# Kernel optimization log

Measured on AMD Instinct MI355X. Metric: run time of the kernel, lower is better.

## Reference

```python
"""Hybrid streaming-encoder trunk (YOCO-style dual path): gMLP spatial-gating layers (mixer A) followed by
forgetting-attention layers (mixer B) that all read ONE shared K/V computed from the stream after the last A layer.
Every layer runs its token-mixer heads and 4 memory cross-attention heads in parallel from one combined input
projection, merged by concatenation into one output projection, then a causal depthwise-conv gated FFN.

Inputs:  x (BATCH, SEQ, D_MODEL), mem (BATCH, 256, D_MODEL), plus parameters.
Output:  (BATCH, SEQ, D_MODEL).
"""
import jax, jax.numpy as jnp
from jax import lax

D_MODEL = 1024
BATCH = 8
SEQ = 2048
DEPTH = 2

N_MEM = 256
HEAD_DIM = 64
MIX_WIDTH = D_MODEL
N_MEM_HEADS = 4
MEM_WIDTH = N_MEM_HEADS * HEAD_DIM
TOK_WIDTH = MIX_WIDTH - MEM_WIDTH
N_FOX_HEADS = TOK_WIDTH // HEAD_DIM
GMLP_BLOCK = 128
GMLP_GROUPS = 4
GMLP_GROUP_WIDTH = TOK_WIDTH // GMLP_GROUPS
D_FF = 2816
CONV_WIDTH = 3
Q_BLOCK = 128
N_A = DEPTH // 2
N_B = DEPTH - N_A
EPS = 1e-6


def rmsnorm(x, g):
    xf = x.astype(jnp.float32)
    y = xf * lax.rsqrt(jnp.mean(xf * xf, axis=-1, keepdims=True) + EPS)
    return (y * g.astype(jnp.float32)).astype(x.dtype)


def memory_attention(q_mem, mem, mem_norm, w_mem_kv):
    b, s = q_mem.shape[:2]
    kv = rmsnorm(mem, mem_norm) @ w_mem_kv
    k = kv[..., :MEM_WIDTH].reshape(b, N_MEM, N_MEM_HEADS, HEAD_DIM)
    v = kv[..., MEM_WIDTH:].reshape(b, N_MEM, N_MEM_HEADS, HEAD_DIM)
    q = q_mem.reshape(b, s, N_MEM_HEADS, HEAD_DIM)
    logits = jnp.einsum("bqhd,bkhd->bhqk", q, k).astype(jnp.float32) * (HEAD_DIM ** -0.5)
    p = jax.nn.softmax(logits, axis=-1).astype(v.dtype)
    o = jnp.einsum("bhqk,bkhd->bqhd", p, v)
    return o.reshape(b, s, MEM_WIDTH)


def gmlp_spatial_gating(u, v, v_norm, w_s, b_s):
    b, s, _ = v.shape
    n = s // GMLP_BLOCK
    vn = rmsnorm(v, v_norm).reshape(b, n, GMLP_BLOCK, GMLP_GROUPS, GMLP_GROUP_WIDTH)
    causal = jnp.tril(jnp.ones((GMLP_BLOCK, GMLP_BLOCK), dtype=bool))
    w = jnp.where(causal[None], w_s, jnp.zeros_like(w_s))
    mixed = jnp.einsum("gts,bnsgc->bntgc", w, vn) + b_s.T[None, None, :, :, None]
    return u * mixed.reshape(b, s, TOK_WIDTH)


def forgetting_attention(q, k, v, log_f_cum):
    s = q.shape[1]
    scale = HEAD_DIM ** -0.5
    c = jnp.transpose(log_f_cum, (0, 2, 1))
    outs = []
    for i in range(s // Q_BLOCK):
        q0, q1 = i * Q_BLOCK, (i + 1) * Q_BLOCK
        logits = jnp.einsum("bqhd,bkhd->bhqk", q[:, q0:q1], k[:, :q1]).astype(jnp.float32) * scale
        decay = c[:, :, q0:q1, None] - c[:, :, None, :q1]
        qpos = jnp.arange(q0, q1)[:, None]
        kpos = jnp.arange(q1)[None, :]
        logits = jnp.where(qpos >= kpos, logits + decay, -jnp.inf)
        p = jax.nn.softmax(logits, axis=-1).astype(v.dtype)
        outs.append(jnp.einsum("bhqk,bkhd->bqhd", p, v[:, :q1]))
    return jnp.concatenate(outs, axis=1)


def conv_ffn(x, w_in, conv_w, conv_b, w_out):
    s = x.shape[1]
    h = x @ w_in
    hp = jnp.pad(h, ((0, 0), (CONV_WIDTH - 1, 0), (0, 0)))
    hc = conv_b + conv_w[CONV_WIDTH - 1] * h
    for j in range(CONV_WIDTH - 1):
        hc = hc + conv_w[j] * hp[:, j:j + s]
    gate, up = hc[..., :D_FF], hc[..., D_FF:]
    return (jax.nn.silu(gate) * up) @ w_out


def setup_inputs(seed: int = 0) -> dict:
    key = jax.random.key(seed)
    ks = iter(jax.random.split(key, 64))

    def nrm(shape, scale):
        return jax.random.normal(next(ks), shape, jnp.float32) * scale

    def gain(shape):
        return 1.0 + nrm(shape, 0.05)

    D = D_MODEL
    inv = D ** -0.5
    inp = {}
    inp["x"] = nrm((BATCH, SEQ, D), 1.0)
    inp["mem"] = nrm((BATCH, N_MEM, D), 1.0)
    inp["a_norm1"] = gain((N_A, D))
    inp["a_w_in"] = nrm((N_A, D, 2 * TOK_WIDTH + MEM_WIDTH), inv)
    inp["a_v_norm"] = gain((N_A, TOK_WIDTH))
    inp["a_w_s"] = nrm((N_A, GMLP_GROUPS, GMLP_BLOCK, GMLP_BLOCK), 0.5 * GMLP_BLOCK ** -0.5)
    inp["a_b_s"] = 1.0 + nrm((N_A, GMLP_GROUPS, GMLP_BLOCK), 0.1)
    inp["a_mem_norm"] = gain((N_A, D))
    inp["a_w_mem_kv"] = nrm((N_A, D, 2 * MEM_WIDTH), inv)
    inp["a_w_out"] = nrm((N_A, MIX_WIDTH, D), MIX_WIDTH ** -0.5)
    inp["a_norm2"] = gain((N_A, D))
    inp["a_ffn_in"] = nrm((N_A, D, 2 * D_FF), inv)
    inp["a_ffn_conv"] = nrm((N_A, CONV_WIDTH, 2 * D_FF), CONV_WIDTH ** -0.5)
    inp["a_ffn_conv_b"] = nrm((N_A, 2 * D_FF), 0.02)
    inp["a_ffn_out"] = nrm((N_A, D_FF, D), D_FF ** -0.5)
    inp["kv_norm"] = gain((D,))
    inp["w_kv"] = nrm((D, 2 * TOK_WIDTH + N_FOX_HEADS), inv)
    inp["b_f"] = jax.random.uniform(next(ks), (N_FOX_HEADS,), jnp.float32, 1.0, 6.0)
    inp["b_norm1"] = gain((N_B, D))
    inp["b_w_q"] = nrm((N_B, D, TOK_WIDTH + MEM_WIDTH), inv)
    inp["b_mem_norm"] = gain((N_B, D))
    inp["b_w_mem_kv"] = nrm((N_B, D, 2 * MEM_WIDTH), inv)
    inp["b_w_out"] = nrm((N_B, MIX_WIDTH, D), MIX_WIDTH ** -0.5)
    inp["b_norm2"] = gain((N_B, D))
    inp["b_ffn_in"] = nrm((N_B, D, 2 * D_FF), inv)
    inp["b_ffn_conv"] = nrm((N_B, CONV_WIDTH, 2 * D_FF), CONV_WIDTH ** -0.5)
    inp["b_ffn_conv_b"] = nrm((N_B, 2 * D_FF), 0.02)
    inp["b_ffn_out"] = nrm((N_B, D_FF, D), D_FF ** -0.5)
    inp["final_norm"] = gain((D,))
    return inp


def reference(x, mem,
              a_norm1, a_w_in, a_v_norm, a_w_s, a_b_s, a_mem_norm, a_w_mem_kv, a_w_out,
              a_norm2, a_ffn_in, a_ffn_conv, a_ffn_conv_b, a_ffn_out,
              kv_norm, w_kv, b_f,
              b_norm1, b_w_q, b_mem_norm, b_w_mem_kv, b_w_out,
              b_norm2, b_ffn_in, b_ffn_conv, b_ffn_conv_b, b_ffn_out,
              final_norm):
    b, s, _ = x.shape
    k_sh = v_sh = log_f_cum = None
    for layer in range(DEPTH):
        if layer < N_A:
            i = layer
            h = rmsnorm(x, a_norm1[i])
            z = h @ a_w_in[i]
            u = jax.nn.gelu(z[..., :TOK_WIDTH])
            vv = jax.nn.gelu(z[..., TOK_WIDTH:2 * TOK_WIDTH])
            q_mem = z[..., 2 * TOK_WIDTH:]
            tok = gmlp_spatial_gating(u, vv, a_v_norm[i], a_w_s[i], a_b_s[i])
            mem_o = memory_attention(q_mem, mem, a_mem_norm[i], a_w_mem_kv[i])
            x = x + jnp.concatenate([tok, mem_o], axis=-1) @ a_w_out[i]
            x = x + conv_ffn(rmsnorm(x, a_norm2[i]), a_ffn_in[i], a_ffn_conv[i], a_ffn_conv_b[i], a_ffn_out[i])
            if layer == N_A - 1:
                kvf = rmsnorm(x, kv_norm) @ w_kv
                k_sh = kvf[..., :TOK_WIDTH].reshape(b, s, N_FOX_HEADS, HEAD_DIM)
                v_sh = kvf[..., TOK_WIDTH:2 * TOK_WIDTH].reshape(b, s, N_FOX_HEADS, HEAD_DIM)
                f_logit = kvf[..., 2 * TOK_WIDTH:].astype(jnp.float32) + b_f.astype(jnp.float32)
                log_f_cum = jnp.cumsum(jax.nn.log_sigmoid(f_logit), axis=1)
        else:
            j = layer - N_A
            h = rmsnorm(x, b_norm1[j])
            z = h @ b_w_q[j]
            q = z[..., :TOK_WIDTH].reshape(b, s, N_FOX_HEADS, HEAD_DIM)
            q_mem = z[..., TOK_WIDTH:]
            tok = forgetting_attention(q, k_sh, v_sh, log_f_cum).reshape(b, s, TOK_WIDTH)
            mem_o = memory_attention(q_mem, mem, b_mem_norm[j], b_w_mem_kv[j])
            x = x + jnp.concatenate([tok, mem_o], axis=-1) @ b_w_out[j]
            x = x + conv_ffn(rmsnorm(x, b_norm2[j]), b_ffn_in[j], b_ffn_conv[j], b_ffn_conv_b[j], b_ffn_out[j])
    return rmsnorm(x, final_norm)
```

## Files before the change

kernel.hip:

```cpp
#define MK_N_LAUNCHES 1
#include <hip/hip_runtime.h>
#include <hip/hip_bf16.h>
#include <cstdio>
#include <cstdint>
#include <cmath>

#define LAS __attribute__((address_space(3)))
#define GAS __attribute__((address_space(1)))
typedef unsigned short bf16_t;
typedef short bf16x8 __attribute__((ext_vector_type(8)));
typedef float f32x4 __attribute__((ext_vector_type(4)));
typedef float f32x2 __attribute__((ext_vector_type(2)));
typedef float f32x16 __attribute__((ext_vector_type(16)));
typedef unsigned u32x4 __attribute__((ext_vector_type(4)));
typedef unsigned u32x2 __attribute__((ext_vector_type(2)));
typedef short s16x4 __attribute__((ext_vector_type(4)));

constexpr int NB = 8, SEQ = 2048, D = 1024, M = NB * SEQ, NMEM = 256, MROWS = NB * NMEM;
constexpr int TOK = 768, MEMW = 256, DFF = 2816, NFOX = 12, ZW = 1792, KVW = 768;
constexpr float EPS = 1e-6f;
constexpr float LOG2E = 1.4426950408889634f;
constexpr float C2 = 0.125f * LOG2E;
constexpr int NWAVES = 8, NTHR = 512;

// ... 369 lines not shown
        for (int j = 0; j < 8; ++j) rsv[j] = rstd_of(ss4, T0 + j);
#pragma unroll
        for (int j = 0; j < 8; ++j) { const float r = rsv[j];
#pragma unroll
            for (int bj = 0; bj < 2; ++bj)
#pragma unroll
                for (int n = 0; n < 2; ++n) acc[j >> 2][bj][j & 3][n] *= r; }
        const int jc0 = u.pn * 128 + wc * 32 + 8 * fq;
        const int run = u.pm * 2 + wr;
        float* hrun = halo + (size_t)run * 4 * 5632 + u.pn * BM + wc * 32 + 8 * fq;
        unsigned pk[2][8][2];
#pragma unroll
        for (int n = 0; n < 2; ++n) {
            if (fr == 0) { *(f32x4*)(hrun + 4 * n) = acc[0][0][0][n]; *(f32x4*)(hrun + 5632 + 4 * n) = acc[0][0][1][n]; *(f32x4*)(hrun + HALF + 4 * n) = acc[0][1][0][n]; *(f32x4*)(hrun + 5632 + HALF + 4 * n) = acc[0][1][1][n]; }
            if (fr == 15) { *(f32x4*)(hrun + 2 * 5632 + 4 * n) = acc[1][0][2][n]; *(f32x4*)(hrun + 3 * 5632 + 4 * n) = acc[1][0][3][n]; *(f32x4*)(hrun + 2 * 5632 + HALF + 4 * n) = acc[1][1][2][n]; *(f32x4*)(hrun + 3 * 5632 + HALF + 4 * n) = acc[1][1][3][n]; }
        }
#pragma unroll
        for (int n = 0; n < 2; ++n) {
            const int cg = jc0 + 4 * n, cu = DFF + cg;
#pragma unroll
            for (int bj = 0; bj < 2; ++bj) {
                const int cc = bj ? cu : cg;
                const f32x4 w0 = *(const f32x4*)(cw + cc), w1 = *(const f32x4*)(cw + 5632 + cc), w2 = *(const f32x4*)(cw + 2 * 5632 + cc), bb = *(const f32x4*)(cb + cc);
                const f32x4 p1 = dpp_shr1(acc[1][bj][3][n]), p2 = dpp_shr1(acc[1][bj][2][n]);
#pragma unroll
                for (int j = 7; j >= 0; --j) {
                    const f32x4 h1 = j >= 1 ? acc[(j >= 1 ? j - 1 : 0) >> 2][bj][(j >= 1 ? j - 1 : 0) & 3][n] : p1;
                    const f32x4 h2 = j >= 2 ? acc[(j >= 2 ? j - 2 : 0) >> 2][bj][(j >= 2 ? j - 2 : 0) & 3][n] : (j == 1 ? p1 : p2);
                    acc[j >> 2][bj][j & 3][n] = bb + w2 * acc[j >> 2][bj][j & 3][n] + w1 * h1 + w0 * h2;
                }
            }
#pragma unroll
            for (int j = 0; j < 8; ++j) {
                const f32x4 cgv = acc[j >> 2][0][j & 3][n], cuv = acc[j >> 2][1][j & 3][n];
                f32x4 o;
#pragma unroll
                for (int e = 0; e < 4; ++e) o[e] = silu_f(cgv[e]) * cuv[e];
                pk[n][j][0] = pk2(o[0], o[1]); pk[n][j][1] = pk2(o[2], o[3]);
            }
        }
#pragma unroll
        for (int j = 0; j < 8; ++j) {
            u32x4 w; w.x = pk[0][j][0]; w.y = pk[0][j][1]; w.z = pk[1][j][0]; w.w = pk[1][j][1];
            *(u32x4*)(g + (size_t)(T0 + j) * DFF + jc0) = w;
        }
    }
};
}

__device__ __forceinline__ void fixup_panel(int pm, bf16_t* g, const float* halo, const float* cw, const float* cb) {
    for (int it = threadIdx.x; it < 4 * 704; it += NTHR) {
        const int rj = it / 704, grp = it % 704, run = 2 * pm + (rj >> 1), j = rj & 1;
        if ((run & 15) == 0) continue;
        const int col = grp * 4, q = col >> 7, i = col & 127, ng = q * 256 + i;
        const float* hc = halo + (size_t)run * 4 * 5632; const float* hp = halo + (size_t)(run - 1) * 4 * 5632;
        f32x4 r[2];
#pragma unroll
        for (int p = 0; p < 2; ++p) {
            const int nn = ng + 128 * p, cc = col + DFF * p;
            const f32x4 h0 = *(const f32x4*)(hc + nn), h1 = *(const f32x4*)(hc + 5632 + nn), p2 = *(const f32x4*)(hp + 2 * 5632 + nn), p3 = *(const f32x4*)(hp + 3 * 5632 + nn);
            const f32x4 w0 = *(const f32x4*)(cw + cc), w1 = *(const f32x4*)(cw + 5632 + cc), w2 = *(const f32x4*)(cw + 2 * 5632 + cc), bb = *(const f32x4*)(cb + cc);
            r[p] = (j == 0) ? (bb + w2 * h0 + w1 * p3 + w0 * p2) : (bb + w2 * h1 + w1 * h0 + w0 * p3);
        }
        u32x2 w; w.x = pk2(silu_f(r[0][0]) * r[1][0], silu_f(r[0][1]) * r[1][1]); w.y = pk2(silu_f(r[0][2]) * r[1][2], silu_f(r[0][3]) * r[1][3]);
        *(u32x2*)(g + (size_t)(run * 128 + j) * DFF + col) = w;
    }
    asm volatile("s_waitcnt vmcnt(0)" ::: "memory");
    __syncthreads();
}

__device__ __forceinline__ void final_phase(int vcu, int G, int wave, int lane, float* xf, const float* ss4, const float* gain) {
    const int gw = vcu * NWAVES + wave, NGW = G * NWAVES;
    f32x4 gv[4];
#pragma unroll
    for (int j = 0; j < 4; ++j) gv[j] = *(const f32x4*)(gain + 4 * lane + 256 * j);
    for (int m = gw; m < M; m += NGW) {
        const float rs = pg8::rstd_of(ss4, m);
        f32x4* xr = (f32x4*)(xf + (size_t)m * D) + lane;
#pragma unroll
        for (int j = 0; j < 4; ++j) { const f32x4 v = xr[64 * j]; xr[64 * j] = v * rs * gv[j]; }
    }
}

struct TJob { const float* W; int ldw; int K; int ncols_valid; const float* gain; bf16_t* dst; };
__device__ __forceinline__ void transpose_item(const float* W, int ldw, int K, int k0, int srccol0, int ncols_valid, const float* gain, float scale, bf16_t* dst, int drow0, LAS float* scr, int lane) {
    const int n = lane & 31; const bool ok = (srccol0 + n) < ncols_valid;
#pragma unroll 8
    for (int i = 0; i < 32; ++i) { const int kk = 2 * i + (lane >> 5);
        float v = ok ? W[(size_t)(k0 + kk) * ldw + srccol0 + n] : 0.f;
        if (gain) v *= gain[k0 + kk];
        scr[kk * 33 + n] = v * scale; }
    asm volatile("s_waitcnt lgkmcnt(0)" ::: "memory");
    const int c = lane & 7;
#pragma unroll
    for (int j = 0; j < 4; ++j) { const int nn = (lane >> 3) + 8 * j; const LAS float* s = scr + (8 * c) * 33 + nn;
        u32x4 o; o.x = pk2(s[0 * 33], s[1 * 33]); o.y = pk2(s[2 * 33], s[3 * 33]); o.z = pk2(s[4 * 33], s[5 * 33]); o.w = pk2(s[6 * 33], s[7 * 33]);
        *(u32x4*)(dst + (size_t)(drow0 + nn) * K + k0 + 8 * c) = o; }
    asm volatile("s_waitcnt lgkmcnt(0)" ::: "memory");
}
__device__ __forceinline__ float row_to_bf16(const float* xrow, bf16_t* orow, int lane) {
    const f32x4* xr = (const f32x4*)xrow + lane;
    f32x4 v[4]; float s = 0.f;
#pragma unroll
    for (int j = 0; j < 4; ++j) { v[j] = xr[64 * j]; s += (v[j][0] * v[j][0] + v[j][1] * v[j][1]) + (v[j][2] * v[j][2] + v[j][3] * v[j][3]); }
    u32x2* o8 = (u32x2*)orow + lane;
#pragma unroll
    for (int j = 0; j < 4; ++j) { u32x2 w; w.x = pk2(v[j][0], v[j][1]); w.y = pk2(v[j][2], v[j][3]); o8[64 * j] = w; }
    return wave_sum(s);
}

namespace attn_body {
using bf16 = __hip_bfloat16;
constexpr int NW = 8, QBLK = 32, QB = QBLK * NW, KVBLK = 64;
__device__ __forceinline__ int crow(int r, int hi) { return (r & 3) + 8 * (r >> 2) + 4 * hi; }
#define SBAR() __builtin_amdgcn_sched_barrier(0)
__device__ __forceinline__ void cmask(f32x16& p0, f32x16& p1, int jb, int qrel, int hi) {
    const float NEG = -INFINITY; int kb = 64 * jb + 4 * hi;
#pragma unroll
    for (int r = 0; r < 16; ++r) { int kv = kb + (r & 3) + 8 * (r >> 2); if (kv > qrel) p0[r] = NEG; if (kv + 32 > qrel) p1[r] = NEG; }
}
constexpr int NSLOT = 3, SLOTB = 8192;
constexpr int LDS_K = 0, LDS_V = NSLOT * SLOTB, LDS_WS = 2 * NSLOT * SLOTB, LDS_OST = LDS_WS + NW * 64 * 4, LDS_ATT = LDS_OST + NW * 4096;
constexpr int LDS_BIAS = LDS_ATT, LDS_WTOT = LDS_BIAS + 8192, ATTN_LDS_BYTES = LDS_WTOT + 64;
__device__ __forceinline__ void glds16(const void* gsrc, unsigned lds_dst) { unsigned keep;
    asm volatile("s_mov_b32 %0, m0\n\ts_mov_b32 m0, %2\n\ts_nop 0\n\tglobal_load_lds_dwordx4 %1, off\n\ts_mov_b32 m0, %0" : "=&s"(keep) : "v"(gsrc), "s"(lds_dst) : "memory"); }
#define WAIT_BAR(N) asm volatile("s_waitcnt vmcnt(" #N ") lgkmcnt(0)\n\ts_barrier" ::: "memory")
typedef __attribute__((address_space(3))) const char* lds_cptr;
typedef short v4i16_t __attribute__((ext_vector_type(4)));
__device__ __forceinline__ void kload8(bf16x8* kf, lds_cptr kp) {
    kf[0] = *(const LAS bf16x8*)(kp);        kf[1] = *(const LAS bf16x8*)(kp + 512);
    kf[2] = *(const LAS bf16x8*)(kp + 2048); kf[3] = *(const LAS bf16x8*)(kp + 2560);
    kf[4] = *(const LAS bf16x8*)(kp + 4096); kf[5] = *(const LAS bf16x8*)(kp + 4608);
    kf[6] = *(const LAS bf16x8*)(kp + 6144); kf[7] = *(const LAS bf16x8*)(kp + 6656);
}
__device__ __forceinline__ void kload2(bf16x8* kf, lds_cptr kp, int j) { kf[2 * j] = *(const LAS bf16x8*)(kp + j * 2048); kf[2 * j + 1] = *(const LAS bf16x8*)(kp + j * 2048 + 512); }
__device__ __forceinline__ s16x4 vtr(lds_cptr p) { return __builtin_bit_cast(s16x4, __builtin_amdgcn_ds_read_tr16_b64_v4i16((LAS v4i16_t*)p)); }
#define MX3(a, b, c) __builtin_fmaxf(__builtin_fmaxf((a), (b)), (c))
__device__ __forceinline__ float rowmax(const f32x16& p0, const f32x16& p1) {
    float a = MX3(p0[0], p0[1], p1[0]), b = MX3(p0[2], p0[3], p1[1]); a = MX3(a, p1[2], p1[3]);
#pragma unroll
    for (int r = 4; r < 16; r += 4) { a = MX3(a, p0[r], p0[r + 1]); b = MX3(b, p0[r + 2], p0[r + 3]); a = MX3(a, p1[r], p1[r + 1]); b = MX3(b, p1[r + 2], p1[r + 3]); }
    float m = __builtin_fmaxf(a, b); auto rr = __builtin_amdgcn_permlane32_swap(__float_as_uint(m), __float_as_uint(m), false, false);
    return __builtin_fmaxf(__uint_as_float(rr[0]), __uint_as_float(rr[1]));
}
__device__ __forceinline__ void pv(f32x16* o, int vb, bf16x8 pa0, bf16x8 pa1, bf16x8 pa2, bf16x8 pa3) {
#pragma unroll
    for (int d0 = 0; d0 < 2; ++d0) { s16x4 lo[4], hi[4];
#pragma unroll
        for (int ks = 0; ks < 4; ++ks) {
            asm volatile("ds_read_b64_tr_b16 %0,%1 offset:%c2" : "=&v"(lo[ks]) : "v"(vb), "i"(d0 * 4096 + ks * 1024) : "memory");
            asm volatile("ds_read_b64_tr_b16 %0,%1 offset:%c2" : "=&v"(hi[ks]) : "v"(vb), "i"(d0 * 4096 + ks * 1024 + 512) : "memory"); }
        asm volatile("s_waitcnt lgkmcnt(0)" ::: "memory"); SBAR();
#define PK(k) (bf16x8){lo[k][0], lo[k][1], lo[k][2], lo[k][3], hi[k][0], hi[k][1], hi[k][2], hi[k][3]}
        o[d0] = __builtin_amdgcn_mfma_f32_32x32x16_bf16(pa0, PK(0), o[d0], 0, 0, 0);
        o[d0] = __builtin_amdgcn_mfma_f32_32x32x16_bf16(pa1, PK(1), o[d0], 0, 0, 0);
        o[d0] = __builtin_amdgcn_mfma_f32_32x32x16_bf16(pa2, PK(2), o[d0], 0, 0, 0);
        o[d0] = __builtin_amdgcn_mfma_f32_32x32x16_bf16(pa3, PK(3), o[d0], 0, 0, 0);
#undef PK
    }
}

template <bool FOX, int THRL, int qp, int kp, int vp, int op>
__device__ __forceinline__ void attn_unit(const bf16* Q, const bf16* __restrict__ K, const bf16* __restrict__ V, bf16* O, int NT, char* shm) {
    int tid = threadIdx.x; asm volatile("" : "+v"(tid));
    const int lane = tid & 63, r32 = lane & 31, hi = lane >> 5; const int wid = __builtin_amdgcn_readfirstlane(tid >> 6);
    const bf16* Qw = Q + (long)(wid * QBLK) * qp;
    const unsigned lds0 = (unsigned)(uintptr_t)shm;
    float* wsf = (float*)(shm + LDS_WS) + wid * 64;
    const bf16* ksrc = K + (long)lane * kp + wid * 8;
    const bf16* vsrc = V + (long)(16 * (wid & 3) + (lane >> 2)) * vp + (wid >> 2) * 32 + (lane & 3) * 8;
    const unsigned kdst = lds0 + LDS_K + wid * 1024, vdst = lds0 + LDS_V + wid * 1024;
#define DMA_K(t, slot) glds16(ksrc + (long)(t) * KVBLK * kp, (unsigned)__builtin_amdgcn_readfirstlane(kdst + (slot)))
#define DMA_V(t, slot) glds16(vsrc + (long)(t) * KVBLK * vp, (unsigned)__builtin_amdgcn_readfirstlane(vdst + (slot)))
    const int vb0 = (int)(lds0 + LDS_V) + ((lane >> 4) & 1) * 32 + (lane & 3) * 8 + (4 * hi + ((lane & 15) >> 2)) * 64;
    const char* Kbase = shm + LDS_K; bf16x8 kf[8];
    const lds_cptr shm3 = (lds_cptr)shm; const lds_cptr kp0 = shm3 + LDS_K + hi * 1024 + r32 * 16; const lds_cptr vp0 = shm3 + LDS_V + ((lane >> 4) & 1) * 32 + (lane & 3) * 8 + (4 * hi + ((lane & 15) >> 2)) * 64;
    const LAS float* biasL = (const LAS float*)(shm3 + LDS_BIAS) + 4 * hi;
    DMA_K(0, 0); DMA_V(0, 0); DMA_K(1, SLOTB);
    bf16x8 qr[4];
#pragma unroll
    for (int d0 = 0; d0 < 4; ++d0) qr[d0] = *reinterpret_cast<const bf16x8*>(&Qw[(long)r32 * qp + d0 * 16 + hi * 8]);
    const int qrel = wid * QBLK + r32;
    float mhat = 0.f, l_reg = 0.f; f32x16 o[2]; o[0] = f32x16{}; o[1] = f32x16{};
    float sq = 0.f;
    if (FOX) sq = -((const LAS float*)(shm3 + LDS_BIAS))[(NT - 4) * KVBLK + qrel];
    bool resc = false;
#define CINIT(C0, C1, t) do { if (FOX) { const LAS float* bp_ = biasL + (t) * KVBLK; \
        _Pragma("unroll") for (int a_ = 0; a_ < 4; ++a_) { const f32x4 b0_ = *(const LAS f32x4*)(bp_ + 8 * a_), b1_ = *(const LAS f32x4*)(bp_ + 32 + 8 * a_); \
            _Pragma("unroll") for (int e_ = 0; e_ < 4; ++e_) { C0[4 * a_ + e_] = b0_[e_] + sq; C1[4 * a_ + e_] = b1_[e_] + sq; } } } \
      else { _Pragma("unroll") for (int r_ = 0; r_ < 16; ++r_) { C0[r_] = sq; C1[r_] = sq; } } } while (0)
#define DECIDE(C0, C1) do { float rm = rowmax(C0, C1); resc = false; \
// ... 175 lines not shown
        lds_ptr vbase = sh + (32 * ks + 4 * fq + (fr >> 2)) * GM_VSTRIDE + (fr & 3) * 8;
#pragma unroll
        for (int nb = 0; nb < 12; ++nb) {
            const s16x4 lo = __builtin_bit_cast(s16x4, __builtin_amdgcn_ds_read_tr16_b64_v4i16((LAS attn_body::v4i16_t*)(vbase + (nb >> 1) * 64 + (nb & 1) * 32)));
            const s16x4 hi = __builtin_bit_cast(s16x4, __builtin_amdgcn_ds_read_tr16_b64_v4i16((LAS attn_body::v4i16_t*)(vbase + 16 * GM_VSTRIDE + (nb >> 1) * 64 + (nb & 1) * 32)));
            const bf16x8 vfrag = (bf16x8){lo[0], lo[1], lo[2], lo[3], hi[0], hi[1], hi[2], hi[3]};
            acc[nb] = __builtin_amdgcn_mfma_f32_16x16x32_bf16(vfrag, wfrag, acc[nb], 0, 0, 0);
        }
    }
    const float bs = b_s[g * 128 + trow];
    const size_t rowoff = (size_t)(t0 + trow);
#pragma unroll
    for (int p = 0; p < 6; ++p) {
        const int c0 = 192 * g + 32 * p + 8 * fq;
        const f32x4 g0 = *(const f32x4*)(vgain + c0), g1 = *(const f32x4*)(vgain + c0 + 4);
        const u32x4 uu = *(const u32x4*)(z + rowoff * ZW + c0);
        f32x4 m0 = acc[2 * p] * g0 + bs, m1 = acc[2 * p + 1] * g1 + bs;
        u32x4 w; w.x = pk2(bf_lo(uu.x) * m0[0], bf_hi(uu.x) * m0[1]); w.y = pk2(bf_lo(uu.y) * m0[2], bf_hi(uu.y) * m0[3]);
        w.z = pk2(bf_lo(uu.z) * m1[0], bf_hi(uu.z) * m1[1]); w.w = pk2(bf_lo(uu.w) * m1[2], bf_hi(uu.w) * m1[3]);
        *(u32x4*)(mix + rowoff * D + c0) = w;
    }
    __syncthreads();
}

constexpr int N_PHASES = 12;
#ifndef MK_REP_PHASE
#define MK_REP_PHASE 0
#endif
#ifndef MK_DBG_PTR
#define MK_DBG_PTR nullptr
#endif
struct Args { const float* in[29]; float* out; unsigned char* ws; int ph_lo, ph_hi, rep, pad; };

__global__ void __launch_bounds__(NTHR, 2) mk_fwd(Args args) {
    extern __shared__ __attribute__((aligned(16))) unsigned char lds[];
    LAS unsigned char* L = (LAS unsigned char*)lds;
    volatile LAS unsigned* MISC = (volatile LAS unsigned*)(L + MISC_OFF);
    const int tid = threadIdx.x, lane = tid & 63, wave = __builtin_amdgcn_readfirstlane(tid >> 6);
    const int G = gridDim.x; const int bx = blockIdx.x; const int vcu = (G % 8 == 0) ? (bx % 8) * (G / 8) + bx / 8 : bx;
    unsigned char* ws = args.ws;
#define in args.in
#define xf args.out
#define P_BF(off) ((bf16_t*)(ws + (off)))
#define P_F32(off) ((float*)(ws + (off)))
#define Win P_BF(WS_WIN)
#define Wmem P_BF(WS_WMEM)
#define AWout P_BF(WS_AWOUT)
#define Affi P_BF(WS_AFFI)
#define Affo P_BF(WS_AFFO)
#define Kvq P_BF(WS_KVQ)
#define BWout P_BF(WS_BWOUT)
#define Bffi P_BF(WS_BFFI)
#define Bffo P_BF(WS_BFFO)
#define xb P_BF(WS_XB)
#define mix P_BF(WS_MIX)
#define memb P_BF(WS_MEMB)
#define memkv P_BF(WS_MEMKV)
#define qmem P_BF(WS_QMEM)
#define ss4 P_F32(WS_SS4)
#define memss P_F32(WS_MEMSS)
#define vssp P_F32(WS_VSSP)
#define lf P_F32(WS_LF)
#define halo P_F32(WS_HALO)
#define zb P_BF(WS_R1)
#define gb P_BF(WS_R1)
#define kb P_BF(WS_KB)
#define vb P_BF(WS_VB)
#define qb P_BF(WS_QB)
    if (tid < 64) ((LAS unsigned*)(L + MISC_OFF))[tid] = 0u;
    __syncthreads();
    const int lo = args.ph_lo, hi = args.ph_hi;
    const bool use_bar = (hi - lo) > 1;
    XcdBarrier bar; bar.bar = (unsigned*)(ws + WS_CTL) + 4096; bar.x = 0; bar.st = nullptr;
    if (use_bar) bar = xcd_barrier_post((unsigned*)(ws + WS_CTL) + 4096, MISC + 8);
#define IN(k) (lo <= (k) && (k) < hi)
#if MK_REP_PHASE
#define REPS(k) for (int rep_ = 0; rep_ < (IN(k) ? (((args.rep >> (k)) & 1) ? 2 : 1) : 0); ++rep_)
#else
#define REPS(k) if (IN(k))
#endif
#define SEAM(k) do { if (IN(k) && IN((k) + 1)) xcd_barrier(bar); } while (0)

    REPS(0) {
        LAS float* scr = (LAS float*)(L + wave * 16384);
        const int gw = vcu * NWAVES + wave, NGW = G * NWAVES;
        constexpr int I0 = 16 * 56, I1 = 16 * 32, I2 = 16 * 32, I3 = 16 * 176, I4 = 44 * 32, I5 = 16 * 88, I6 = 16 * 32, I7 = 16 * 176, I8 = 44 * 32;
        constexpr int NITEMS = I0 + I1 + I2 + I3 + I4 + I5 + I6 + I7 + I8;
        for (int it = gw; it < NITEMS; it += NGW) {
            int r = it;
            if (r < I0) { const int nb = r % 56, kb_ = r / 56; transpose_item(in[3], ZW, D, 64 * kb_, 32 * nb, ZW, in[2], (32 * nb >= 1536) ? C2 : 1.f, Win, 32 * nb, scr, lane); continue; } r -= I0;
            if (r < I1) { const int nb = r % 32, kb_ = r / 32; const bool lb = nb >= 16;
                transpose_item(lb ? in[21] : in[8], 512, D, 64 * kb_, 32 * (nb & 15), 512, lb ? in[20] : in[7], 1.f, Wmem, 32 * nb, scr, lane); continue; } r -= I1;
            if (r < I2) { const int nb = r % 32, kb_ = r / 32; transpose_item(in[9], D, D, 64 * kb_, 32 * nb, D, nullptr, 1.f, AWout, 32 * nb, scr, lane); continue; } r -= I2;
            if (r < I3 || (r >= I3 + I4 + I5 + I6 && r < I3 + I4 + I5 + I6 + I7)) { const bool lb = r >= I3; if (lb) r -= I3 + I4 + I5 + I6;
                const int nb = r % 176, kb_ = r / 176; const int n0 = 32 * nb, q = n0 >> 8, i = n0 & 255; const int src = (i < 128) ? (128 * q + i) : (DFF + 128 * q + (i - 128));
                transpose_item(lb ? in[24] : in[11], 5632, D, 64 * kb_, src, 5632, lb ? in[23] : in[10], 1.f, lb ? Bffi : Affi, n0, scr, lane); continue; } r -= I3;
            if (r < I4) { const int nb = r % 32, kb_ = r / 32; transpose_item(in[14], D, DFF, 64 * kb_, 32 * nb, D, nullptr, 1.f, Affo, 32 * nb, scr, lane); continue; } r -= I4;
            if (r < I5) { const int nb = r % 88, kb_ = r / 88; const int n0 = 32 * nb;
                if (n0 < 1536) transpose_item(in[16], 1548, D, 64 * kb_, n0, 1548, in[15], 1.f, Kvq, n0, scr, lane);
                else if (n0 < 2560) transpose_item(in[19], D, D, 64 * kb_, n0 - 1536, D, in[18], C2, Kvq, n0, scr, lane);
                else transpose_item(in[16], 1548, D, 64 * kb_, 1536 + (n0 - 2560), (n0 == 2560) ? 1548 : 0, in[15], 1.f, Kvq, n0, scr, lane);
                continue; } r -= I5;
            if (r < I6) { const int nb = r % 32, kb_ = r / 32; transpose_item(in[22], D, D, 64 * kb_, 32 * nb, D, nullptr, 1.f, BWout, 32 * nb, scr, lane); continue; } r -= I6;
            r -= I7;
            { const int nb = r % 32, kb_ = r / 32; transpose_item(in[27], D, DFF, 64 * kb_, 32 * nb, D, nullptr, 1.f, Bffo, 32 * nb, scr, lane); }
        }
        for (int m = gw; m < M; m += NGW) { const float s = row_to_bf16(in[0] + (size_t)m * D, xb + (size_t)m * D, lane); if (lane == 0) *(f32x4*)(ss4 + (size_t)m * 4) = (f32x4){s, 0.f, 0.f, 0.f}; }
        for (int m = gw; m < MROWS; m += NGW) { const float s = row_to_bf16(in[1] + (size_t)m * D, memb + (size_t)m * D, lane); if (lane == 0) *(f32x4*)(memss + (size_t)m * 4) = (f32x4){s, 0.f, 0.f, 0.f}; }
    }
    SEAM(0);
    REPS(1) {
        pg8::Sched S; S.init(M, ZW, D, G, bx, xb, Win); S.extra(MROWS, 1024, memb, Wmem);
        pg8::EpiIn E{zb, memkv, qmem, ss4, memss, vssp};
        pg8::gemm_phase<pg8::EpiIn, true, false>(L, S, E);
    }
    SEAM(1);
    REPS(2) {
        for (int uidx = vcu; uidx < 512; uidx += G) gmlp_unit(uidx >> 6, (uidx >> 2) & 15, uidx & 3, zb, vssp, in[5], in[6], in[4], mix, (char*)lds);
        for (int uidx = vcu; uidx < 256; uidx += G) { const int b = uidx >> 5, h = (uidx >> 3) & 3, qt = uidx & 7;
            const size_t row0 = (size_t)b * SEQ + qt * 256;
            attn_body::attn_unit<false, 8, MEMW, 1024, 1024, D>((const attn_body::bf16*)qmem + row0 * MEMW + 64 * h, (const attn_body::bf16*)memkv + (size_t)b * NMEM * 1024 + 64 * h,
                                           (const attn_body::bf16*)memkv + (size_t)b * NMEM * 1024 + 256 + 64 * h, (attn_body::bf16*)mix + row0 * D + TOK + 64 * h, 4, (char*)lds); }
    }
    SEAM(2);
    REPS(3) {
        pg8::Sched S; S.init(M, D, D, G, bx, mix, AWout);
        pg8::EpiRes<true, false> E{in[0], xf, xb, ss4};
        pg8::gemm_phase<pg8::EpiRes<true, false>, false, false>(L, S, E);
    }
    SEAM(3);
    REPS(4) {
        pg8::Sched S; S.init(M, 2 * DFF, D, G, bx, xb, Affi);
        pg8::EpiFfn E{gb, halo, ss4, in[12], in[13]};
        pg8::gemm_phase<pg8::EpiFfn, true, true>(L, S, E);
    }
    SEAM(4);
    if (IN(5)) {
        pg8::Sched S; S.init(M, D, DFF, G, bx, gb, Affo);
        { pg8::Unit u0; if (S.next(0, u0)) fixup_panel(u0.pm, gb, halo, in[12], in[13]); }
        pg8::EpiRes<false, false> E{nullptr, xf, xb, ss4};
        pg8::gemm_phase<pg8::EpiRes<false, false>, false, false>(L, S, E);
    }
    SEAM(5);
    REPS(6) {
        pg8::Sched S; S.init(M, 2816, D, G, bx, xb, Kvq);
        pg8::EpiKvq E{kb, vb, qb, qmem, lf, ss4, in[17]};
        pg8::gemm_phase<pg8::EpiKvq, true, false>(L, S, E);
    }
    SEAM(6);
    REPS(7) {
        for (int v = vcu; v < 256; v += G) {
            const int grp = v >> 3, k8 = v & 7;
            const unsigned tbe = k8 == 0 ? 0x000c1cu : k8 == 1 ? 0x040d1du : k8 == 2 ? 0x05081eu : k8 == 3 ? 0x011018u : k8 == 4 ? 0x021419u : k8 == 5 ? 0x06111au : k8 == 6 ? 0x091215u : 0x0a0e16u;
#pragma unroll 1
            for (int i = 0; i < 3; ++i) {
                const unsigned e = (tbe >> (8 * i)) & 0xffu; const int qb_ = (int)(e >> 2), cp = (int)(e & 3u);
                const int bh = grp * 3 + cp, b = bh / NFOX, h = bh % NFOX;
                const int NT = 4 * qb_ + 4; const size_t rowb = (size_t)b * SEQ, row0 = rowb + qb_ * 256;
                attn_body::bias_scan(lf + ((size_t)b * NFOX + h) * SEQ, NT * 64, (char*)lds);
                attn_body::attn_unit<true, 8, KVW, KVW, KVW, D>((const attn_body::bf16*)qb + row0 * KVW + 64 * h, (const attn_body::bf16*)kb + rowb * KVW + 64 * h,
                                              (const attn_body::bf16*)vb + rowb * KVW + 64 * h, (attn_body::bf16*)mix + row0 * D + 64 * h, NT, (char*)lds);
            }
        }
        for (int uidx = vcu; uidx < 256; uidx += G) { const int b = uidx >> 5, h = (uidx >> 3) & 3, qt = uidx & 7;
            const size_t row0 = (size_t)b * SEQ + qt * 256;
            attn_body::attn_unit<false, 8, MEMW, 1024, 1024, D>((const attn_body::bf16*)qmem + row0 * MEMW + 64 * h, (const attn_body::bf16*)memkv + (size_t)b * NMEM * 1024 + 512 + 64 * h,
                                           (const attn_body::bf16*)memkv + (size_t)b * NMEM * 1024 + 768 + 64 * h, (attn_body::bf16*)mix + row0 * D + TOK + 64 * h, 4, (char*)lds); }
    }
    SEAM(7);
    if (IN(8)) {
        pg8::Sched S; S.init(M, D, D, G, bx, mix, BWout);
        pg8::EpiRes<false, false> E{nullptr, xf, xb, ss4};
        pg8::gemm_phase<pg8::EpiRes<false, false>, false, false>(L, S, E);
    }
    SEAM(8);
    if (IN(9)) {
        pg8::Sched S; S.init(M, 2 * DFF, D, G, bx, xb, Bffi);
        pg8::EpiFfn E{gb, halo, ss4, in[25], in[26]};
        pg8::gemm_phase<pg8::EpiFfn, true, true>(L, S, E);
    }
    SEAM(9);
    if (IN(10)) {
        pg8::Sched S; S.init(M, D, DFF, G, bx, gb, Bffo);
        { pg8::Unit u0; if (S.next(0, u0)) fixup_panel(u0.pm, gb, halo, in[25], in[26]); }
        pg8::EpiRes<false, true> E{nullptr, xf, xb, ss4};
        pg8::gemm_phase<pg8::EpiRes<false, true>, false, false>(L, S, E);
    }
    SEAM(10);
    if (IN(11)) final_phase(vcu, G, wave, lane, xf, ss4, in[28]);
#undef IN
#undef REPS
#undef SEAM
#undef in
#undef xf
#undef Win
#undef Wmem
#undef AWout
#undef Affi
#undef Affo
#undef Kvq
#undef BWout
#undef Bffi
#undef Bffo
#undef xb
#undef mix
#undef memb
#undef memkv
#undef qmem
#undef ss4
#undef memss
#undef vssp
#undef lf
#undef halo
#undef zb
#undef gb
#undef kb
#undef vb
// ... 33 lines not shown
```

Before: 1.119 ms.

## Defer weight transpose-conversion into later phases and software-pipeline item loads

Only the weights needed by the first GEMM (Win, Wmem) are still converted to bf16 in phase 0. The rest are converted later, by idle blocks after the phase-1 GEMM, at the start of phase 2, and after the FFN-in GEMM, each before the phase that consumes them. Item loads are now vectorised f32x4 and double-buffered across items, and the x/mem row conversion handles two rows per wave. This aims to shorten the serial phase-0 prologue and hide conversion in tail or idle time. It relies on G==256 block-count assumptions and on the ordering of phases for correctness.

```diff
diff --git a/kernel.hip b/kernel.hip
--- a/kernel.hip
+++ b/kernel.hip
@@ -475,31 +475,72 @@
     }
 }
 
-struct TJob { const float* W; int ldw; int K; int ncols_valid; const float* gain; bf16_t* dst; };
-__device__ __forceinline__ void transpose_item(const float* W, int ldw, int K, int k0, int srccol0, int ncols_valid, const float* gain, float scale, bf16_t* dst, int drow0, LAS float* scr, int lane) {
-    const int n = lane & 31; const bool ok = (srccol0 + n) < ncols_valid;
-#pragma unroll 8
-    for (int i = 0; i < 32; ++i) { const int kk = 2 * i + (lane >> 5);
-        float v = ok ? W[(size_t)(k0 + kk) * ldw + srccol0 + n] : 0.f;
-        if (gain) v *= gain[k0 + kk];
-        scr[kk * 33 + n] = v * scale; }
+struct ItemD { const float* W; const float* gain; bf16_t* dst; int ldw, K, k0, src0, valid, drow0; float scale; };
+constexpr int IT_WIN = 16 * 56, IT_WMEM = 16 * 32, IT_WOUT = 16 * 32, IT_FFI = 16 * 176, IT_FFO = 44 * 32, IT_KVQ = 16 * 88;
+constexpr int IT0_WIN = 0, IT0_WMEM = IT0_WIN + IT_WIN, IT0_AWOUT = IT0_WMEM + IT_WMEM, IT0_AFFI = IT0_AWOUT + IT_WOUT, IT0_AFFO = IT0_AFFI + IT_FFI, IT0_KVQ = IT0_AFFO + IT_FFO,
+              IT0_BWOUT = IT0_KVQ + IT_KVQ, IT0_BFFI = IT0_BWOUT + IT_WOUT, IT0_BFFO = IT0_BFFI + IT_FFI, IT_TOTAL = IT0_BFFO + IT_FFO;
+__device__ __forceinline__ ItemD item_desc(int it, const float* const* in, unsigned char* ws) {
+    ItemD d; d.scale = 1.f; d.gain = nullptr;
+    if (it < IT0_WMEM) { const int r = it - IT0_WIN, nb = r % 56, kb_ = r / 56; d.W = in[3]; d.ldw = ZW; d.K = D; d.k0 = 64 * kb_; d.src0 = 32 * nb; d.valid = ZW; d.gain = in[2]; d.scale = (32 * nb >= 1536) ? C2 : 1.f; d.dst = (bf16_t*)(ws + WS_WIN); d.drow0 = 32 * nb; }
+    else if (it < IT0_AWOUT) { const int r = it - IT0_WMEM, nb = r % 32, kb_ = r / 32; const bool lb = nb >= 16; d.W = lb ? in[21] : in[8]; d.ldw = 512; d.K = D; d.k0 = 64 * kb_; d.src0 = 32 * (nb & 15); d.valid = 512; d.gain = lb ? in[20] : in[7]; d.dst = (bf16_t*)(ws + WS_WMEM); d.drow0 = 32 * nb; }
+    else if (it < IT0_AFFI) { const int r = it - IT0_AWOUT, nb = r % 32, kb_ = r / 32; d.W = in[9]; d.ldw = D; d.K = D; d.k0 = 64 * kb_; d.src0 = 32 * nb; d.valid = D; d.dst = (bf16_t*)(ws + WS_AWOUT); d.drow0 = 32 * nb; }
+    else if (it < IT0_AFFO || (it >= IT0_BFFI && it < IT0_BFFO)) { const bool lb = it >= IT0_BFFI; const int r = it - (lb ? IT0_BFFI : IT0_AFFI), nb = r % 176, kb_ = r / 176; const int n0 = 32 * nb, q = n0 >> 8, i = n0 & 255;
+        d.W = lb ? in[24] : in[11]; d.ldw = 5632; d.K = D; d.k0 = 64 * kb_; d.src0 = (i < 128) ? (128 * q + i) : (DFF + 128 * q + (i - 128)); d.valid = 5632; d.gain = lb ? in[23] : in[10]; d.dst = (bf16_t*)(ws + (lb ? WS_BFFI : WS_AFFI)); d.drow0 = n0; }
+    else if (it < IT0_KVQ || it >= IT0_BFFO) { const bool lb = it >= IT0_BFFO; const int r = it - (lb ? IT0_BFFO : IT0_AFFO), nb = r % 32, kb_ = r / 32; d.W = lb ? in[27] : in[14]; d.ldw = D; d.K = DFF; d.k0 = 64 * kb_; d.src0 = 32 * nb; d.valid = D; d.dst = (bf16_t*)(ws + (lb ? WS_BFFO : WS_AFFO)); d.drow0 = 32 * nb; }
+    else if (it < IT0_BWOUT) { const int r = it - IT0_KVQ, nb = r % 88, kb_ = r / 88; const int n0 = 32 * nb; d.K = D; d.k0 = 64 * kb_; d.dst = (bf16_t*)(ws + WS_KVQ); d.drow0 = n0;
+        if (n0 < 1536) { d.W = in[16]; d.ldw = 1548; d.src0 = n0; d.valid = 1548; d.gain = in[15]; }
+        else if (n0 < 2560) { d.W = in[19]; d.ldw = D; d.src0 = n0 - 1536; d.valid = D; d.gain = in[18]; d.scale = C2; }
+        else { d.W = in[16]; d.ldw = 1548; d.src0 = 1536 + (n0 - 2560); d.valid = (n0 == 2560) ? 1548 : 0; d.gain = in[15]; } }
+    else { const int r = it - IT0_BWOUT, nb = r % 32, kb_ = r / 32; d.W = in[22]; d.ldw = D; d.K = D; d.k0 = 64 * kb_; d.src0 = 32 * nb; d.valid = D; d.dst = (bf16_t*)(ws + WS_BWOUT); d.drow0 = 32 * nb; }
+    return d;
+}
+__device__ __forceinline__ void item_load(const ItemD& d, int lane, f32x4 (&v)[8], float (&gv)[8]) {
+    const int r = lane >> 3, c4 = 4 * (lane & 7); const bool ok = (d.src0 + c4 + 3) < d.valid;
+#pragma unroll
+    for (int i = 0; i < 8; ++i) { v[i] = ok ? *(const f32x4*)(d.W + (size_t)(d.k0 + r + 8 * i) * d.ldw + d.src0 + c4) : (f32x4){0.f, 0.f, 0.f, 0.f}; gv[i] = d.gain ? d.gain[d.k0 + r + 8 * i] * d.scale : d.scale; }
+}
+__device__ __forceinline__ void item_store(const ItemD& d, int lane, const f32x4 (&v)[8], const float (&gv)[8], LAS float* scr) {
+    const int r = lane >> 3, c4 = 4 * (lane & 7);
+#pragma unroll
+    for (int i = 0; i < 8; ++i) { const f32x4 x = v[i] * gv[i]; LAS float* p = scr + (r + 8 * i) * 33 + c4; p[0] = x[0]; p[1] = x[1]; p[2] = x[2]; p[3] = x[3]; }
     asm volatile("s_waitcnt lgkmcnt(0)" ::: "memory");
     const int c = lane & 7;
 #pragma unroll
     for (int j = 0; j < 4; ++j) { const int nn = (lane >> 3) + 8 * j; const LAS float* s = scr + (8 * c) * 33 + nn;
         u32x4 o; o.x = pk2(s[0 * 33], s[1 * 33]); o.y = pk2(s[2 * 33], s[3 * 33]); o.z = pk2(s[4 * 33], s[5 * 33]); o.w = pk2(s[6 * 33], s[7 * 33]);
-        *(u32x4*)(dst + (size_t)(drow0 + nn) * K + k0 + 8 * c) = o; }
+        *(u32x4*)(d.dst + (size_t)(d.drow0 + nn) * d.K + d.k0 + 8 * c) = o; }
     asm volatile("s_waitcnt lgkmcnt(0)" ::: "memory");
 }
-__device__ __forceinline__ float row_to_bf16(const float* xrow, bf16_t* orow, int lane) {
-    const f32x4* xr = (const f32x4*)xrow + lane;
-    f32x4 v[4]; float s = 0.f;
-#pragma unroll
-    for (int j = 0; j < 4; ++j) { v[j] = xr[64 * j]; s += (v[j][0] * v[j][0] + v[j][1] * v[j][1]) + (v[j][2] * v[j][2] + v[j][3] * v[j][3]); }
-    u32x2* o8 = (u32x2*)orow + lane;
-#pragma unroll
-    for (int j = 0; j < 4; ++j) { u32x2 w; w.x = pk2(v[j][0], v[j][1]); w.y = pk2(v[j][2], v[j][3]); o8[64 * j] = w; }
-    return wave_sum(s);
+__device__ __forceinline__ void convert_items(int first, int count, int w, int nw, const float* const* in, unsigned char* ws, LAS float* scr, int lane) {
+    int it = first + w; const int end = first + count;
+    if (it >= end) return;
+    f32x4 va[8], vb[8]; float ga[8], gb_[8];
+    ItemD da = item_desc(it, in, ws), db = da;
+    item_load(da, lane, va, ga);
+    for (;;) {
+        const int itb = it + nw; const bool hb = itb < end;
+        if (hb) { db = item_desc(itb, in, ws); item_load(db, lane, vb, gb_); }
+        item_store(da, lane, va, ga, scr);
+        if (!hb) break;
+        it = itb + nw; const bool ha = it < end;
+        if (ha) { da = item_desc(it, in, ws); item_load(da, lane, va, ga); }
+        item_store(db, lane, vb, gb_, scr);
+        if (!ha) break;
+    }
+}
+__device__ __forceinline__ void rows2_to_bf16(const float* x0, bf16_t* o0, float* ss0, int lane) {
+    f32x4 v[2][4];
+#pragma unroll
+    for (int r = 0; r < 2; ++r)
+#pragma unroll
+        for (int j = 0; j < 4; ++j) v[r][j] = ((const f32x4*)(x0 + (size_t)r * D) + lane)[64 * j];
+#pragma unroll
+    for (int r = 0; r < 2; ++r) { float s = 0.f;
+#pragma unroll
+        for (int j = 0; j < 4; ++j) { s += (v[r][j][0] * v[r][j][0] + v[r][j][1] * v[r][j][1]) + (v[r][j][2] * v[r][j][2] + v[r][j][3] * v[r][j][3]);
+            u32x2 w; w.x = pk2(v[r][j][0], v[r][j][1]); w.y = pk2(v[r][j][2], v[r][j][3]); ((u32x2*)(o0 + (size_t)r * D) + lane)[64 * j] = w; }
+        s = wave_sum(s);
+        if (lane == 0) *(f32x4*)(ss0 + (size_t)r * 4) = (f32x4){s, 0.f, 0.f, 0.f}; }
 }
 
 namespace attn_body {
@@ -841,40 +882,23 @@
 #define SEAM(k) do { if (IN(k) && IN((k) + 1)) xcd_barrier(bar); } while (0)
 
     REPS(0) {
-        LAS float* scr = (LAS float*)(L + wave * 16384);
         const int gw = vcu * NWAVES + wave, NGW = G * NWAVES;
-        constexpr int I0 = 16 * 56, I1 = 16 * 32, I2 = 16 * 32, I3 = 16 * 176, I4 = 44 * 32, I5 = 16 * 88, I6 = 16 * 32, I7 = 16 * 176, I8 = 44 * 32;
-        constexpr int NITEMS = I0 + I1 + I2 + I3 + I4 + I5 + I6 + I7 + I8;
-        for (int it = gw; it < NITEMS; it += NGW) {
-            int r = it;
-            if (r < I0) { const int nb = r % 56, kb_ = r / 56; transpose_item(in[3], ZW, D, 64 * kb_, 32 * nb, ZW, in[2], (32 * nb >= 1536) ? C2 : 1.f, Win, 32 * nb, scr, lane); continue; } r -= I0;
-            if (r < I1) { const int nb = r % 32, kb_ = r / 32; const bool lb = nb >= 16;
-                transpose_item(lb ? in[21] : in[8], 512, D, 64 * kb_, 32 * (nb & 15), 512, lb ? in[20] : in[7], 1.f, Wmem, 32 * nb, scr, lane); continue; } r -= I1;
-            if (r < I2) { const int nb = r % 32, kb_ = r / 32; transpose_item(in[9], D, D, 64 * kb_, 32 * nb, D, nullptr, 1.f, AWout, 32 * nb, scr, lane); continue; } r -= I2;
-            if (r < I3 || (r >= I3 + I4 + I5 + I6 && r < I3 + I4 + I5 + I6 + I7)) { const bool lb = r >= I3; if (lb) r -= I3 + I4 + I5 + I6;
-                const int nb = r % 176, kb_ = r / 176; const int n0 = 32 * nb, q = n0 >> 8, i = n0 & 255; const int src = (i < 128) ? (128 * q + i) : (DFF + 128 * q + (i - 128));
-                transpose_item(lb ? in[24] : in[11], 5632, D, 64 * kb_, src, 5632, lb ? in[23] : in[10], 1.f, lb ? Bffi : Affi, n0, scr, lane); continue; } r -= I3;
-            if (r < I4) { const int nb = r % 32, kb_ = r / 32; transpose_item(in[14], D, DFF, 64 * kb_, 32 * nb, D, nullptr, 1.f, Affo, 32 * nb, scr, lane); continue; } r -= I4;
-            if (r < I5) { const int nb = r % 88, kb_ = r / 88; const int n0 = 32 * nb;
-                if (n0 < 1536) transpose_item(in[16], 1548, D, 64 * kb_, n0, 1548, in[15], 1.f, Kvq, n0, scr, lane);
-                else if (n0 < 2560) transpose_item(in[19], D, D, 64 * kb_, n0 - 1536, D, in[18], C2, Kvq, n0, scr, lane);
-                else transpose_item(in[16], 1548, D, 64 * kb_, 1536 + (n0 - 2560), (n0 == 2560) ? 1548 : 0, in[15], 1.f, Kvq, n0, scr, lane);
-                continue; } r -= I5;
-            if (r < I6) { const int nb = r % 32, kb_ = r / 32; transpose_item(in[22], D, D, 64 * kb_, 32 * nb, D, nullptr, 1.f, BWout, 32 * nb, scr, lane); continue; } r -= I6;
-            r -= I7;
-            { const int nb = r % 32, kb_ = r / 32; transpose_item(in[27], D, DFF, 64 * kb_, 32 * nb, D, nullptr, 1.f, Bffo, 32 * nb, scr, lane); }
-        }
-        for (int m = gw; m < M; m += NGW) { const float s = row_to_bf16(in[0] + (size_t)m * D, xb + (size_t)m * D, lane); if (lane == 0) *(f32x4*)(ss4 + (size_t)m * 4) = (f32x4){s, 0.f, 0.f, 0.f}; }
-        for (int m = gw; m < MROWS; m += NGW) { const float s = row_to_bf16(in[1] + (size_t)m * D, memb + (size_t)m * D, lane); if (lane == 0) *(f32x4*)(memss + (size_t)m * 4) = (f32x4){s, 0.f, 0.f, 0.f}; }
+        convert_items(IT0_WIN, IT_WIN + IT_WMEM, gw, NGW, in, ws, (LAS float*)(L + wave * 16384), lane);
+        for (int m = 2 * gw; m < M; m += 2 * NGW) rows2_to_bf16(in[0] + (size_t)m * D, xb + (size_t)m * D, ss4 + (size_t)m * 4, lane);
+        for (int m = 2 * gw; m < MROWS; m += 2 * NGW) rows2_to_bf16(in[1] + (size_t)m * D, memb + (size_t)m * D, memss + (size_t)m * 4, lane);
     }
     SEAM(0);
     REPS(1) {
         pg8::Sched S; S.init(M, ZW, D, G, bx, xb, Win); S.extra(MROWS, 1024, memb, Wmem);
         pg8::EpiIn E{zb, memkv, qmem, ss4, memss, vssp};
         pg8::gemm_phase<pg8::EpiIn, true, false>(L, S, E);
+        if (G == 256 && bx >= 224) convert_items(IT0_AWOUT, IT_WOUT + 1792, (bx - 224) * NWAVES + wave, 32 * NWAVES, in, ws, (LAS float*)(L + wave * 16384), lane);
     }
     SEAM(1);
     REPS(2) {
+        if (G == 256) convert_items(IT0_AFFI + 1792, IT_FFI - 1792, vcu * NWAVES + wave, G * NWAVES, in, ws, (LAS float*)(L + wave * 16384), lane);
+        else convert_items(IT0_AWOUT, IT_WOUT + IT_FFI, vcu * NWAVES + wave, G * NWAVES, in, ws, (LAS float*)(L + wave * 16384), lane);
+        __syncthreads();
         for (int uidx = vcu; uidx < 512; uidx += G) gmlp_unit(uidx >> 6, (uidx >> 2) & 15, uidx & 3, zb, vssp, in[5], in[6], in[4], mix, (char*)lds);
         for (int uidx = vcu; uidx < 256; uidx += G) { const int b = uidx >> 5, h = (uidx >> 3) & 3, qt = uidx & 7;
             const size_t row0 = (size_t)b * SEQ + qt * 256;
@@ -892,6 +916,8 @@
         pg8::Sched S; S.init(M, 2 * DFF, D, G, bx, xb, Affi);
         pg8::EpiFfn E{gb, halo, ss4, in[12], in[13]};
         pg8::gemm_phase<pg8::EpiFfn, true, true>(L, S, E);
+        if (G == 256) { if (bx >= 128) convert_items(IT0_AFFO, IT_TOTAL - IT0_AFFO, (bx - 128) * NWAVES + wave, 128 * NWAVES, in, ws, (LAS float*)(L + wave * 16384), lane); }
+        else convert_items(IT0_AFFO, IT_TOTAL - IT0_AFFO, vcu * NWAVES + wave, G * NWAVES, in, ws, (LAS float*)(L + wave * 16384), lane);
     }
     SEAM(4);
     if (IN(5)) {
```

New measurement: 1.046 ms. -6.5%, faster.
